# Optimization experiments

Hardware: AMD Instinct MI355X
Metric: run time of the kernel (lower is better)

The kernel has to match this reference:

```python
"""One conditioned hybrid decoder layer: parallel stick-breaking attention and multi-head latent attention branches.

Inputs:
  x          (BATCH, SEQ, D_MODEL) float32 residual stream
  c          (BATCH, D_MODEL) float32 per-sequence conditioning vector
  positions  (BATCH, SEQ) int32 token positions (rotary phase of the MLA branch)
  per-layer parameters stacked on a leading DEPTH axis, final norm gain (D_MODEL,)
Output:
  (BATCH, SEQ, D_MODEL) final-RMSNormed residual stream.

Per layer: h = adaLN(RMSNorm(x), c); one combined input projection of h is split into
stick-breaking q/k/v + SiLU gate, MLA q-latent / kv-latent / shared rotary key + SiLU gate,
and two per-channel sigmoid merge gates. Each branch output is SiLU-gated, projected to
D_MODEL, the two branches are merged by their sigmoid gates, passed through one output
projection and added to the residual through the adaLN gate.
"""
import math
import jax, jax.numpy as jnp
from jax import lax
import numpy as np

D_MODEL = 1024
BATCH = 4
SEQ = 4096
DEPTH = 1

SB_HEADS = 8
SB_HEAD_DIM = 64
SB_WIDTH = SB_HEADS * SB_HEAD_DIM
MLA_HEADS = 8
MLA_NOPE_DIM = 64
MLA_ROPE_DIM = 32
MLA_V_DIM = 64
MLA_Q_RANK = 384
MLA_KV_RANK = 256
MLA_WIDTH = MLA_HEADS * MLA_V_DIM
MLA_QK_DIM = MLA_NOPE_DIM + MLA_ROPE_DIM

Q_BLOCK = 128
ROPE_BASE = 10000.0
EPS = 1e-6

SPLITS = (SB_WIDTH, SB_WIDTH, SB_WIDTH, SB_WIDTH,
          MLA_Q_RANK, MLA_KV_RANK, MLA_ROPE_DIM, MLA_WIDTH,
          D_MODEL, D_MODEL)
IN_WIDTH = int(sum(SPLITS))
SPLIT_POINTS = tuple(int(v) for v in np.cumsum(SPLITS)[:-1])


def rmsnorm(x, g):
    xf = x.astype(jnp.float32)
    y = xf * lax.rsqrt(jnp.mean(xf * xf, axis=-1, keepdims=True) + EPS)
    return (y * g.astype(jnp.float32)).astype(x.dtype)


def rope(x, positions):
    r = x.shape[-1]
    inv_freq = ROPE_BASE ** (-jnp.arange(0, r, 2, dtype=jnp.float32) / r)
    ang = positions.astype(jnp.float32)[:, :, None, None] * inv_freq
    cos, sin = jnp.cos(ang), jnp.sin(ang)
    xf = x.astype(jnp.float32)
    x1, x2 = xf[..., : r // 2], xf[..., r // 2:]
    return jnp.concatenate([x1 * cos - x2 * sin, x1 * sin + x2 * cos], axis=-1)


def to_blocks(t):
    b, h, s, d = t.shape
    return t.reshape(b, h, s // Q_BLOCK, Q_BLOCK, d).transpose(2, 0, 1, 3, 4)


def from_blocks(t):
    n, b, h, q, d = t.shape
    return t.transpose(1, 2, 0, 3, 4).reshape(b, h, n * q, d)


def stick_breaking_attention(q, k, v):
    s_len = k.shape[2]
    scale = 1.0 / math.sqrt(q.shape[-1])
    key_idx = jnp.arange(s_len)

    def block(args):
        qb, i = args
        z = jnp.einsum('bhqd,bhkd->bhqk', qb, k) * scale
        q_idx = i * Q_BLOCK + jnp.arange(Q_BLOCK)
        strict = key_idx[None, :] < q_idx[:, None]
        log_one_minus = jnp.where(strict, jax.nn.log_sigmoid(-z), 0.0)
        suffix = lax.cumsum(log_one_minus, axis=3, reverse=True) - log_one_minus
        w = jnp.where(strict, jnp.exp(jax.nn.log_sigmoid(z) + suffix), 0.0)
        return jnp.einsum('bhqk,bhkd->bhqd', w, v)

    n_blk = s_len // Q_BLOCK
    out = lax.map(block, (to_blocks(q), jnp.arange(n_blk)))
    return from_blocks(out)


def latent_attention(q_nope, q_pe, k_nope, k_pe, v):
    s_len = k_nope.shape[2]
    scale = 1.0 / math.sqrt(MLA_QK_DIM)
    key_idx = jnp.arange(s_len)

    def block(args):
        qn, qp, i = args
        sc = (jnp.einsum('bhqd,bhkd->bhqk', qn, k_nope)
              + jnp.einsum('bhqr,bkr->bhqk', qp, k_pe)) * scale
        q_idx = i * Q_BLOCK + jnp.arange(Q_BLOCK)
        causal = key_idx[None, :] <= q_idx[:, None]
        p = jax.nn.softmax(jnp.where(causal, sc, -jnp.inf), axis=-1)
        return jnp.einsum('bhqk,bhkd->bhqd', p, v)

    n_blk = s_len // Q_BLOCK
    out = lax.map(block, (to_blocks(q_nope), to_blocks(q_pe), jnp.arange(n_blk)))
    return from_blocks(out)


def split_heads(t, h):
    b, s, w = t.shape
    return t.reshape(b, s, h, w // h).transpose(0, 2, 1, 3)


def merge_heads(t):
    b, h, s, d = t.shape
    return t.transpose(0, 2, 1, 3).reshape(b, s, h * d)


def setup_inputs(seed: int = 0) -> dict:
    key = jax.random.key(seed)
    ks = jax.random.split(key, 16)
    f32 = jnp.float32

    def nrm(k, shape, fan_in, mult=1.0):
        return jax.random.normal(k, shape, f32) * (mult * fan_in ** -0.5)

    x = jax.random.normal(ks[0], (BATCH, SEQ, D_MODEL), f32)
    c = jax.random.normal(ks[1], (BATCH, D_MODEL), f32)
    positions = jnp.broadcast_to(jnp.arange(SEQ, dtype=jnp.int32), (BATCH, SEQ))
    w_ada = nrm(ks[2], (DEPTH, D_MODEL, 3 * D_MODEL), D_MODEL, 0.2)
    b_ada = jax.random.normal(ks[3], (DEPTH, 3 * D_MODEL), f32) * 0.02
    norm_gain = 1.0 + 0.02 * jax.random.normal(ks[4], (DEPTH, D_MODEL), f32)
    w_in = nrm(ks[5], (DEPTH, D_MODEL, IN_WIDTH), D_MODEL)
    q_norm_gain = 1.0 + 0.02 * jax.random.normal(ks[6], (DEPTH, MLA_Q_RANK), f32)
    w_uq = nrm(ks[7], (DEPTH, MLA_Q_RANK, MLA_HEADS * MLA_QK_DIM), MLA_Q_RANK)
    kv_norm_gain = 1.0 + 0.02 * jax.random.normal(ks[8], (DEPTH, MLA_KV_RANK), f32)
    w_ukv = nrm(ks[9], (DEPTH, MLA_KV_RANK, MLA_HEADS * (MLA_NOPE_DIM + MLA_V_DIM)), MLA_KV_RANK)
    w_branch_a = nrm(ks[10], (DEPTH, SB_WIDTH, D_MODEL), SB_WIDTH)
    w_branch_b = nrm(ks[11], (DEPTH, MLA_WIDTH, D_MODEL), MLA_WIDTH)
    w_out = nrm(ks[12], (DEPTH, D_MODEL, D_MODEL), D_MODEL)
    final_norm_gain = 1.0 + 0.02 * jax.random.normal(ks[13], (D_MODEL,), f32)
    return {"x": x, "c": c, "positions": positions, "w_ada": w_ada, "b_ada": b_ada,
            "norm_gain": norm_gain, "w_in": w_in, "q_norm_gain": q_norm_gain, "w_uq": w_uq,
            "kv_norm_gain": kv_norm_gain, "w_ukv": w_ukv, "w_branch_a": w_branch_a,
            "w_branch_b": w_branch_b, "w_out": w_out, "final_norm_gain": final_norm_gain}


def reference(x, c, positions, w_ada, b_ada, norm_gain, w_in, q_norm_gain, w_uq,
              kv_norm_gain, w_ukv, w_branch_a, w_branch_b, w_out, final_norm_gain):
    b, s, _ = x.shape
    f32 = jnp.float32
    for l in range(DEPTH):
        mod = c @ w_ada[l] + b_ada[l]
        shift, scale, gate = jnp.split(mod, 3, axis=-1)
        h = rmsnorm(x, norm_gain[l]) * (1.0 + scale[:, None, :]) + shift[:, None, :]

        proj = h @ w_in[l]
        (sb_q, sb_k, sb_v, sb_z, c_q, c_kv, k_rot, mla_z, g_a, g_b) = jnp.split(proj, SPLIT_POINTS, axis=-1)

        o_a = stick_breaking_attention(split_heads(sb_q, SB_HEADS).astype(f32),
                                       split_heads(sb_k, SB_HEADS).astype(f32),
                                       split_heads(sb_v, SB_HEADS).astype(f32))
        o_a = merge_heads(o_a).astype(x.dtype)
        y_a = (o_a * jax.nn.silu(sb_z)) @ w_branch_a[l]

        q = (rmsnorm(c_q, q_norm_gain[l]) @ w_uq[l]).reshape(b, s, MLA_HEADS, MLA_QK_DIM)
        q_nope = q[..., :MLA_NOPE_DIM].astype(f32)
        q_pe = rope(q[..., MLA_NOPE_DIM:], positions)
        kv = (rmsnorm(c_kv, kv_norm_gain[l]) @ w_ukv[l]).reshape(b, s, MLA_HEADS, MLA_NOPE_DIM + MLA_V_DIM)
        k_nope = kv[..., :MLA_NOPE_DIM].astype(f32)
        v_b = kv[..., MLA_NOPE_DIM:].astype(f32)
        k_pe = rope(k_rot[:, :, None, :], positions)[:, :, 0, :]
        o_b = latent_attention(q_nope.transpose(0, 2, 1, 3), q_pe.transpose(0, 2, 1, 3),
                               k_nope.transpose(0, 2, 1, 3), k_pe, v_b.transpose(0, 2, 1, 3))
        o_b = merge_heads(o_b).astype(x.dtype)
        y_b = (o_b * jax.nn.silu(mla_z)) @ w_branch_b[l]

        merged = jax.nn.sigmoid(g_a) * y_a + jax.nn.sigmoid(g_b) * y_b
        x = x + gate[:, None, :] * (merged @ w_out[l])
    return rmsnorm(x, final_norm_gain)
```

## Files before the change

### kernel.hip

```cpp
#include <hip/hip_runtime.h>
#include <hip/hip_cooperative_groups.h>
#include <stdint.h>
#include <stdio.h>
namespace cg = cooperative_groups;
#ifndef PROBE_DUP
#define PROBE_DUP 0
#endif

#define DI __device__ __forceinline__
typedef unsigned short bf16_t;
typedef __attribute__((ext_vector_type(8))) short bf16x8;
typedef __attribute__((ext_vector_type(4))) short s16x4;
typedef __attribute__((ext_vector_type(16))) float f32x16;
typedef __attribute__((ext_vector_type(2))) float f32x2;
typedef __attribute__((ext_vector_type(2))) __bf16 bf16x2v;
typedef __attribute__((ext_vector_type(4))) unsigned u32x4;
typedef __attribute__((ext_vector_type(2))) unsigned u32x2;
typedef __attribute__((ext_vector_type(4))) float f32x4;
#define MFMA(a, b, c) __builtin_amdgcn_mfma_f32_32x32x16_bf16((a), (b), (c), 0, 0, 0)

constexpr int NTOK = 16384, SEQL = 4096, DM = 1024;
constexpr int INW = 5280, INWP = 5376;
constexpr int NTHREADS = 512;
constexpr float LOG2E = 1.4426950408889634f;
// ... 76 lines not shown
  return __builtin_bit_cast(bf16x8, p);
}
DI int crow(int reg, int h) { return (reg & 3) + 8 * (reg >> 2) + 4 * h; }
DI int opaque_tid() { int t = threadIdx.x; asm volatile("" : "+v"(t)); return t; }
DI float half_max(float v) {
  unsigned u = __float_as_uint(v);
  auto r = __builtin_amdgcn_permlane32_swap(u, u, false, false);
  return fmaxf(__uint_as_float(r[0]), __uint_as_float(r[1]));
}
DI float half_sum(float v) {
  unsigned u = __float_as_uint(v);
  auto r = __builtin_amdgcn_permlane32_swap(u, u, false, false);
  return __uint_as_float(r[0]) + __uint_as_float(r[1]);
}
DI float sigmoidf_fast(float v) { return __builtin_amdgcn_rcpf(1.f + __builtin_amdgcn_exp2f(-v * LOG2E)); }
DI float siluf_fast(float v) { return v * sigmoidf_fast(v); }

#define XB_TMO      128
#define XB_XCNT(j)  (256  + 64 * (j))
#define XB_XSUB(j)  (1280 + 64 * (j))
#define XB_XGEN(j)  (2304 + 64 * (j))
#define XB_TOP      3328
#define XB_TOPGEN   3392
#define XCD_BAR_WORDS 3456
#define XB_SPIN_CAP (1u << 18)
#define LAS __attribute__((address_space(3)))
DI unsigned xb_ld(unsigned* p)              { return __hip_atomic_load(p, __ATOMIC_RELAXED, __HIP_MEMORY_SCOPE_AGENT); }
DI unsigned xb_add(unsigned* p, unsigned v) { return __hip_atomic_fetch_add(p, v, __ATOMIC_RELAXED, __HIP_MEMORY_SCOPE_AGENT); }
DI unsigned xb_xcc_id() { return (unsigned)__builtin_amdgcn_s_getreg((3 << 11) | 20) & 0xFu; }
#define XB_SPIN(cond, bar) do { unsigned _sp = 0; while (cond) { __builtin_amdgcn_s_sleep(1); \
    if ((++_sp & 255u) == 0u) { if (xb_ld(&(bar)[XB_TMO])) break; if (_sp > XB_SPIN_CAP) { atomicAdd(&(bar)[XB_TMO], 1u); break; } } } } while (0)
struct XcdBarrier { unsigned* bar; unsigned x; volatile LAS unsigned* st; };
DI XcdBarrier xcd_barrier_post(unsigned* bar, volatile LAS unsigned* st) {
  XcdBarrier b; b.bar = bar; b.x = xb_xcc_id(); b.st = st;
  if (threadIdx.x == 0) (void)xb_add(&bar[XB_XCNT(b.x)], 1u);
  return b;
}
DI void xcd_barrier_complete(unsigned* bar, unsigned x, unsigned& nloc, unsigned& nx) {
  const unsigned G = gridDim.x * gridDim.y * gridDim.z;
  unsigned sum, cnt, mine, sp = 0u;
  for (;;) {
    sum = 0u; cnt = 0u; mine = 0u;
#pragma unroll
    for (unsigned j = 0; j < 16; ++j) { const unsigned c = xb_ld(&bar[XB_XCNT(j)]); sum += c; cnt += (c > 0u) ? 1u : 0u; mine = (j == x) ? c : mine; }
    if (sum == G) break;
    __builtin_amdgcn_s_sleep(1);
    if ((++sp & 255u) == 0u) { if (xb_ld(&bar[XB_TMO])) break; if (sp > XB_SPIN_CAP) { atomicAdd(&bar[XB_TMO], 1u); break; } }
  }
  nloc = mine > 0u ? mine : 1u; nx = cnt > 0u ? cnt : 1u;
}
DI void xcd_barrier(unsigned* bar_, volatile LAS unsigned* st_) {
  XcdBarrier b; b.bar = bar_; b.st = st_; b.x = 0;
  asm volatile("s_waitcnt vmcnt(0)" ::: "memory");
  __syncthreads();
  if (threadIdx.x == 0) {
    unsigned* bar = b.bar;
    b.x = xb_xcc_id();
    __builtin_amdgcn_s_waitcnt(0);
    unsigned nloc = b.st[0], nx = b.st[1];
    if (nloc == 0u) { xcd_barrier_complete(bar, b.x, nloc, nx); b.st[0] = nloc; b.st[1] = nx; }
    const unsigned old = xb_add(&bar[XB_XSUB(b.x)], 1u);
    const unsigned gen = old / nloc;
    if (old + 1u == (gen + 1u) * nloc) {
      __builtin_amdgcn_fence(__ATOMIC_RELEASE, "agent");
      asm volatile("s_waitcnt vmcnt(0)" ::: "memory");
      const unsigned og = xb_add(&bar[XB_TOP], 1u);
      const unsigned tg = og / nx;
      if (og + 1u == (tg + 1u) * nx) xb_add(&bar[XB_TOPGEN], 1u);
      else XB_SPIN(xb_ld(&bar[XB_TOPGEN]) == tg, bar);
      __builtin_amdgcn_fence(__ATOMIC_ACQUIRE, "agent");
      xb_add(&bar[XB_XGEN(b.x)], 1u);
      asm volatile("s_waitcnt vmcnt(0)" ::: "memory");
    } else {
      XB_SPIN(xb_ld(&bar[XB_XGEN(b.x)]) == gen, bar);
      __builtin_amdgcn_fence(__ATOMIC_ACQUIRE, "agent");
      asm volatile("s_waitcnt vmcnt(0)" ::: "memory");
    }
  }
  __syncthreads();
}

constexpr int GSTR = 72;
constexpr int GBUF = 128 * GSTR;
constexpr int SMEM_BYTES = 131072 + 4096;

constexpr int G8_HT = 128 * 64;
DI int lds_byte(int r, int c) { const int st = (r >> 4) * 2 + (c >> 5), rr = r & 15, cc = c & 31, ob = rr * 64 + cc * 2; return st * 1024 + (ob ^ (((ob >> 9) & 1) << 5)); }
DI void stage_rc(int b, int& R, int& C) { const int st = b / 1024, sb = b % 1024, swz = sb ^ (((sb >> 9) & 1) << 5); R = (st >> 1) * 16 + swz / 64; C = (st & 1) * 32 + (swz % 64) / 2; }

DI void gemm8_tile(const bf16_t* __restrict__ A, const bf16_t* __restrict__ Bt, const int K, bf16_t* shm, f32x4 (&acc)[2][2][4][2]) {
  const int tid = opaque_tid();
  const int wid = tid >> 6, lane = tid & 63, wr = wid >> 2, wc = wid & 3, fr = lane & 15, fq = lane >> 4;
  const int swz = (fr * 64 + fq * 16) ^ ((fr >> 3) << 5);
  const char* aRd = (const char*)shm + swz + wr * 8192;
  const char* bRd = (const char*)shm + 65536 + swz + wc * 4096;
  int sr0, sc0, sr1, sc1;
  stage_rc(tid * 16, sr0, sc0);
  stage_rc(tid * 16 + 8192, sr1, sc1);
  const unsigned so0 = (unsigned)(sr0 * K + sc0) * 2u, so1 = (unsigned)(sr1 * K + sc1) * 2u;
  char* const stw = (char*)shm + __builtin_amdgcn_readfirstlane(tid & ~63) * 16;
  const char* const Ab = (const char*)A;
  const char* const Bb = (const char*)Bt;
#define SA(b, h) (((b) * 2 + (h)) * 16384)
#define SB(b, h) ((4 + (b) * 2 + (h)) * 16384)
#define STAGE(P, BASE, br, kt) do { const char* g_ = (BASE) + ((long)(br) * K + (long)(kt) * 64) * 2;                        \
    __builtin_amdgcn_global_load_lds((const unsigned*)(g_ + so0), (unsigned*)(stw + (P)), 16, 0, 0);                          \
    __builtin_amdgcn_global_load_lds((const unsigned*)(g_ + so1), (unsigned*)(stw + (P) + 8192), 16, 0, 0); } while (0)
#define LDA(dst, b, h) _Pragma("unroll") for (int m = 0; m < 4; ++m) _Pragma("unroll") for (int k = 0; k < 2; ++k) \
    dst[m][k] = *reinterpret_cast<const bf16x8*>(aRd + ((b) * 2 + (h)) * 16384 + (m * 2 + k) * 1024)
#define LDB(dst, b, h) _Pragma("unroll") for (int n = 0; n < 2; ++n) _Pragma("unroll") for (int k = 0; k < 2; ++k) \
    dst[n][k] = *reinterpret_cast<const bf16x8*>(bRd + ((b) * 2 + (h)) * 16384 + (n * 2 + k) * 1024)
#define MMA(ai, bj, At_, Bt_) do { __builtin_amdgcn_s_setprio(1);                                                          \
    _Pragma("unroll") for (int m = 0; m < 4; ++m) _Pragma("unroll") for (int n = 0; n < 2; ++n) _Pragma("unroll") for (int k = 0; k < 2; ++k) \
      acc[ai][bj][m][n] = __builtin_amdgcn_mfma_f32_16x16x32_bf16(At_[m][k], Bt_[n][k], acc[ai][bj][m][n], 0, 0, 0);       \
    __builtin_amdgcn_s_setprio(0); } while (0)
#define WAIT_V(n) asm volatile("s_waitcnt vmcnt(" #n ")" ::: "memory")
#define WAIT_L(n) asm volatile("s_waitcnt lgkmcnt(" #n ")" ::: "memory")
#define BAR __builtin_amdgcn_s_barrier()
#define SCHED __builtin_amdgcn_sched_barrier(0)
  bf16x8 At[4][2], B0[2][2], B1[2][2];
  const int nt = K / 64;
  STAGE(SB(0, 0), Bb, 0, 0); STAGE(SA(0, 0), Ab, 0, 0);
  STAGE(SB(0, 1), Bb, 128, 0); STAGE(SA(0, 1), Ab, 128, 0);
  if (wr == 1) BAR;
  WAIT_V(4); BAR;
  STAGE(SB(1, 0), Bb, 0, 1); STAGE(SA(1, 0), Ab, 0, 1); STAGE(SB(1, 1), Bb, 128, 1);
  WAIT_V(6); BAR;
  for (int t = 0; t < nt - 2; t += 2) {
    LDB(B0, 0, 0); SCHED; LDA(At, 0, 0); STAGE(SA(1, 1), Ab, 128, t + 1);
    WAIT_L(8); BAR; WAIT_L(0); MMA(0, 0, At, B0); BAR; SCHED;
    LDB(B1, 0, 1); STAGE(SB(0, 0), Bb, 0, t + 2);
    BAR; WAIT_L(0); MMA(0, 1, At, B1); BAR;
    LDA(At, 0, 1); STAGE(SA(0, 0), Ab, 0, t + 2);
    BAR; WAIT_L(0); MMA(1, 0, At, B0); BAR; SCHED;
    STAGE(SB(0, 1), Bb, 128, t + 2);
    WAIT_V(6); BAR; MMA(1, 1, At, B1); BAR;
    LDB(B0, 1, 0); SCHED; LDA(At, 1, 0); STAGE(SA(0, 1), Ab, 128, t + 2);
    WAIT_L(8); BAR; WAIT_L(0); MMA(0, 0, At, B0); BAR; SCHED;
    LDB(B1, 1, 1); STAGE(SB(1, 0), Bb, 0, t + 3);
    BAR; WAIT_L(0); MMA(0, 1, At, B1); BAR;
    LDA(At, 1, 1); STAGE(SA(1, 0), Ab, 0, t + 3);
    BAR; WAIT_L(0); MMA(1, 0, At, B0); BAR; SCHED;
    STAGE(SB(1, 1), Bb, 128, t + 3);
    WAIT_V(6); BAR; MMA(1, 1, At, B1); BAR;
  }
  { LDB(B0, 0, 0); LDA(At, 0, 0); STAGE(SA(1, 1), Ab, 128, nt - 1);
    BAR; WAIT_L(0); MMA(0, 0, At, B0); BAR;
    LDB(B1, 0, 1); BAR; WAIT_L(0); MMA(0, 1, At, B1); BAR;
    LDA(At, 0, 1); WAIT_V(4); BAR; WAIT_L(0); MMA(1, 0, At, B0); MMA(1, 1, At, B1); BAR; }
  { LDB(B0, 1, 0); LDA(At, 1, 0); WAIT_V(2); BAR; WAIT_L(0); MMA(0, 0, At, B0); BAR;
    LDB(B1, 1, 1); WAIT_V(0); BAR; WAIT_L(0); MMA(0, 1, At, B1); BAR;
    LDA(At, 1, 1); BAR; WAIT_L(0); MMA(1, 0, At, B0); MMA(1, 1, At, B1); BAR; }
  if (wr == 0) BAR;
#undef SA
#undef SB
#undef STAGE
#undef LDA
#undef LDB
#undef MMA
#undef WAIT_V
#undef WAIT_L
#undef BAR
#undef SCHED
}


DI void zero_acc8(f32x4 (&acc)[2][2][4][2]) {
#pragma unroll
  for (int a = 0; a < 2; ++a)
#pragma unroll
    for (int b = 0; b < 2; ++b)
#pragma unroll
      for (int m = 0; m < 4; ++m)
#pragma unroll
        for (int n = 0; n < 2; ++n) acc[a][b][m][n] = f32x4{0.f, 0.f, 0.f, 0.f};
}

constexpr int CSTR = 132;
DI void accq_to_lds(const f32x4 (&q)[4][2], float* sC) {
  const int tid = opaque_tid(), wid = tid >> 6, lane = tid & 63, wr = wid >> 2, wc = wid & 3, fr = lane & 15, fq = lane >> 4;
#pragma unroll
  for (int m = 0; m < 4; ++m)
#pragma unroll
    for (int n = 0; n < 2; ++n)
#pragma unroll
      for (int j = 0; j < 4; ++j) sC[(wr * 64 + m * 16 + fq * 4 + j) * CSTR + wc * 32 + n * 16 + fr] = q[m][n][j];
}
template <class F>
DI void epi_rows(const float* sC, F f) {
  const int tx = opaque_tid();
#pragma unroll
  for (int i = 0; i < 4; ++i) {
    const int c = tx + 512 * i, row = c >> 4, cc = (c & 15) * 8;
    const float4 a = *(const float4*)(sC + row * CSTR + cc), b = *(const float4*)(sC + row * CSTR + cc + 4);
    const float v[8] = {a.x, a.y, a.z, a.w, b.x, b.y, b.z, b.w};
    f(i, row, cc, v);
  }
}
DI void store8(bf16_t* p, const float (&v)[8]) { *(bf16x8*)p = pack8(v[0], v[1], v[2], v[3], v[4], v[5], v[6], v[7]); }
DI void epi_vt(const float* sC, bf16_t* VT, int m0, int head0, int c0, int ncol_log2) {
  const int b = m0 >> 12, s0 = m0 & 4095;
  const int nitems = 16 << ncol_log2;
  for (int c = opaque_tid(); c < nitems; c += 512) {
    const int col = c & ((1 << ncol_log2) - 1), rc = c >> ncol_log2;
    float v[8];
#pragma unroll
    for (int j = 0; j < 8; ++j) v[j] = sC[(rc * 8 + j) * CSTR + c0 + col];
    const int head = head0 + (col >> 6), d = col & 63;
    store8(VT + ((size_t)((b * 8 + head) * 64 + d)) * SEQL + s0 + rc * 8, v);
  }
}
DI void rope8(const float* sC, const float* ROPE, int tok, int row, int cc, float (&v)[8]) {
  const float* pr = sC + row * CSTR + (cc ^ 16);
  const bool upper = (cc & 16) != 0;
  const int f0 = cc & 15;
  const float* tb = ROPE + (size_t)tok * 32;
#pragma unroll
  for (int j = 0; j < 8; ++j) {
    const float o = pr[j], cs = tb[f0 + j], sn = tb[16 + f0 + j];
    v[j] = upper ? (o * sn + v[j] * cs) : (v[j] * cs - o * sn);
  }
}

DI void wconv_unit(const float* __restrict__ src, int Nsrc, int K, bf16_t* __restrict__ dst, const float* __restrict__ gain, int ng, int kg, int mode, float* tile, const int tid) {
  {
    const int k = tid >> 2, cq = tid & 3;
    const int n = ng * 64 + cq * 16;
    int sc = n;
    if (mode == 1) { sc = (n < 2688) ? n : (n < 5248 ? n + 32 : (n < 5280 ? n - 2560 : -1)); }
    const int kk = kg * 64 + k;
    float4 v[4];
    if (sc >= 0) {
      const float* sp = src + (size_t)kk * Nsrc + sc;
#pragma unroll
      for (int i = 0; i < 4; ++i) v[i] = *(const float4*)(sp + 4 * i);
      if (gain) { const float g = gain[kk];
#pragma unroll
        for (int i = 0; i < 4; ++i) { v[i].x *= g; v[i].y *= g; v[i].z *= g; v[i].w *= g; } }
    } else {
#pragma unroll
      for (int i = 0; i < 4; ++i) v[i] = make_float4(0.f, 0.f, 0.f, 0.f);
    }
    float* tp = tile + k * 65 + cq * 16;
#pragma unroll
    for (int i = 0; i < 4; ++i) { tp[4 * i] = v[i].x; tp[4 * i + 1] = v[i].y; tp[4 * i + 2] = v[i].z; tp[4 * i + 3] = v[i].w; }
  }
  __syncthreads();
  {
    const int n = tid >> 2, kc = tid & 3;
    float o[16];
#pragma unroll
    for (int j = 0; j < 16; ++j) o[j] = tile[(kc * 16 + j) * 65 + n];
    bf16_t* dp = dst + (size_t)(ng * 64 + n) * K + kg * 64 + kc * 16;
    *(bf16x8*)dp = pack8(o[0], o[1], o[2], o[3], o[4], o[5], o[6], o[7]);
    *(bf16x8*)(dp + 8) = pack8(o[8], o[9], o[10], o[11], o[12], o[13], o[14], o[15]);
  }
  __syncthreads();
}

DI void phase_prep(const Params& p, char* smem) {
  if (blockIdx.x == 0 && threadIdx.x < 16) { p.counter()[threadIdx.x] = 0; }
  for (int i = blockIdx.x * NTHREADS + threadIdx.x; i < 2 * NTOK; i += gridDim.x * NTHREADS) p.SSQ()[i] = 0.f;
  const int half = threadIdx.x >> 8, tid = threadIdx.x & 255;
  constexpr int U_MOD = 96 * 4, U_WIN = 84 * 16, U_WUQ = 12 * 6, U_WUKV = 16 * 4, U_WA = 16 * 8, U_WB = 16 * 8, U_WO = 16 * 16, U_ROPE = 1024;
  constexpr int U_TOTAL = U_MOD + U_ROPE + U_WIN + U_WUQ + U_WUKV + U_WA + U_WB + U_WO;
  float* tile = (float*)smem + half * (64 * 65 + 64);
  for (int up = blockIdx.x; up < U_TOTAL / 2; up += gridDim.x) {
    int v = 2 * up + half;
    if (v < U_MOD) {
      const int cg32 = v >> 2, kq = v & 3, n0 = cg32 * 32;
// ... 86 lines not shown
      for (int i = 0; i < 2; ++i) {
        const int e = 8 * (lane + 64 * i);
        const float4 g0 = *(const float4*)(gs + e), g1 = *(const float4*)(gs + e + 4);
        const float4 s0 = *(const float4*)(sh + e), s1 = *(const float4*)(sh + e + 4);
        *(bf16x8*)(p.Hb() + (size_t)row * DM + e) =
            pack8(v[2 * i].x * rn * g0.x + s0.x, v[2 * i].y * rn * g0.y + s0.y, v[2 * i].z * rn * g0.z + s0.z, v[2 * i].w * rn * g0.w + s0.w,
                  v[2 * i + 1].x * rn * g1.x + s1.x, v[2 * i + 1].y * rn * g1.y + s1.y, v[2 * i + 1].z * rn * g1.z + s1.z, v[2 * i + 1].w * rn * g1.w + s1.w);
      }
    }
  }
  __syncthreads();
}

DI void g1_epi(const Params& p, const float* sC, const int m0, const int n0, const int ct, const bool do_ssq) {
    if (ct < 4) {
      epi_rows(sC, [&](int, int row, int cc, const float (&v)[8]) {
        float o[8];
#pragma unroll
        for (int j = 0; j < 8; ++j) o[j] = v[j] * QS_SCALE;
        store8(p.Qsb() + (size_t)(m0 + row) * 512 + n0 + cc, o); });
    } else if (ct < 8) {
      epi_rows(sC, [&](int, int row, int cc, const float (&v)[8]) { store8(p.Ksb() + (size_t)(m0 + row) * 512 + n0 - 512 + cc, v); });
    } else if (ct < 12) {
      epi_vt(sC, p.VTsb(), m0, (n0 - 1024) >> 6, 0, 7);
    } else if (ct < 16) {
      epi_rows(sC, [&](int, int row, int cc, const float (&v)[8]) {
        float o[8];
#pragma unroll
        for (int j = 0; j < 8; ++j) o[j] = siluf_fast(v[j]);
        store8(p.Zsb() + (size_t)(m0 + row) * 512 + n0 - 1536 + cc, o); });
    } else if (ct < 19) {
      epi_rows(sC, [&](int, int row, int cc, const float (&v)[8]) {
        store8(p.CQ() + (size_t)(m0 + row) * 384 + n0 - 2048 + cc, v);
        float q = 0.f;
#pragma unroll
        for (int j = 0; j < 8; ++j) q += v[j] * v[j];
        q += __shfl_xor(q, 1); q += __shfl_xor(q, 2); q += __shfl_xor(q, 4); q += __shfl_xor(q, 8);
        if (do_ssq && (threadIdx.x & 15) == 0) atomicAdd(p.SSQ() + m0 + row, q); });
    } else if (ct < 21) {
      epi_rows(sC, [&](int, int row, int cc, const float (&v)[8]) {
        store8(p.CKV() + (size_t)(m0 + row) * 256 + n0 - 2432 + cc, v);
        float q = 0.f;
#pragma unroll
        for (int j = 0; j < 8; ++j) q += v[j] * v[j];
        q += __shfl_xor(q, 1); q += __shfl_xor(q, 2); q += __shfl_xor(q, 4); q += __shfl_xor(q, 8);
        if (do_ssq && (threadIdx.x & 15) == 0) atomicAdd(p.SSQ() + NTOK + m0 + row, q); });
    } else if (ct < 25) {
      epi_rows(sC, [&](int, int row, int cc, const float (&v)[8]) {
        float o[8];
#pragma unroll
        for (int j = 0; j < 8; ++j) o[j] = siluf_fast(v[j]);
        store8(p.Zmla() + (size_t)(m0 + row) * 512 + n0 - 2688 + cc, o); });
    } else if (ct < 33) {
      epi_rows(sC, [&](int, int row, int cc, const float (&v)[8]) {
        float o[8];
#pragma unroll
        for (int j = 0; j < 8; ++j) o[j] = sigmoidf_fast(v[j]);
        store8(p.GA() + (size_t)(m0 + row) * 1024 + n0 - 3200 + cc, o); });
    } else if (ct < 41) {
      epi_rows(sC, [&](int, int row, int cc, const float (&v)[8]) {
        float o[8];
#pragma unroll
        for (int j = 0; j < 8; ++j) o[j] = sigmoidf_fast(v[j]);
        store8(p.GB() + (size_t)(m0 + row) * 1024 + n0 - 4224 + cc, o); });
    } else {
      epi_rows(sC, [&](int, int row, int cc, const float (&v)[8]) {
        if (cc < 32) {
          float o[8];
#pragma unroll
          for (int j = 0; j < 8; ++j) o[j] = v[j];
          rope8(sC, p.ROPE(), m0 + row, row, cc, o);
          store8(p.KPE() + (size_t)(m0 + row) * 32 + cc, o);
        } });
    }
}

DI void g1_tile(const Params& p, char* smem, const int rt, const int ct2, const bool do_ssq) {
  bf16_t* shm = (bf16_t*)smem;
  float* sC = (float*)smem;
  const int m0 = rt * 256, n0 = ct2 * 256;
  f32x4 acc[2][2][4][2];
  zero_acc8(acc);
  gemm8_tile(p.Hb() + (size_t)m0 * DM, p.WinT() + (size_t)n0 * DM, DM, shm, acc);
#pragma unroll
  for (int ai = 0; ai < 2; ++ai)
#pragma unroll
    for (int bj = 0; bj < 2; ++bj) {
      __syncthreads();
      accq_to_lds(acc[ai][bj], sC);
      __syncthreads();
      g1_epi(p, sC, m0 + ai * 128, n0 + bj * 128, ct2 * 2 + bj, do_ssq);
    }
  __syncthreads();
}

constexpr int G1_NCT = 20;
DI void phase_g1(const Params& p, char* smem, bool do_ssq = true) {
  const int xq = blockIdx.x & 7, lb = blockIdx.x >> 3, nlb = gridDim.x >> 3;
  const bool xmap = (gridDim.x & 7) == 0;
  for (int t = xmap ? lb : (int)blockIdx.x; t < (xmap ? 8 * G1_NCT : 64 * G1_NCT); t += (xmap ? nlb : (int)gridDim.x)) {
    int rt, ct2;
    if (xmap) { ct2 = t >> 3; rt = 8 * xq + (t & 7); } else { rt = t / G1_NCT; ct2 = t % G1_NCT; }
    g1_tile(p, smem, rt, ct2, do_ssq);
  }
}

DI void g2_epi_q(const Params& p, const float* sC, const float* rsq, const int m0, const int n0) {
  epi_rows(sC, [&](int, int row, int cc, const float (&v)[8]) {
    const int col = n0 + cc;
    float o[8];
#pragma unroll
    for (int j = 0; j < 8; ++j) o[j] = v[j];
    if (((col >> 5) % 3) == 2) rope8(sC, p.ROPE(), m0 + row, row, cc, o);
    const float sc = rsq[row] * QM_SCALE;
#pragma unroll
    for (int j = 0; j < 8; ++j) o[j] *= sc;
    store8(p.Qmla() + (size_t)(m0 + row) * 768 + col, o);
  });
}
DI void g2_epi_kv(const Params& p, const float* sC, const float* rsq, const int m0, const int head) {
  epi_rows(sC, [&](int, int row, int cc, const float (&v)[8]) {
    if (cc < 64) {
      const float sc = rsq[row];
      float o[8];
#pragma unroll
      for (int j = 0; j < 8; ++j) o[j] = v[j] * sc;
      store8(p.Knope() + (size_t)(m0 + row) * 512 + head * 64 + cc, o);
    } });
  const int b = m0 >> 12, s0 = m0 & 4095;
  for (int c = opaque_tid(); c < 1024; c += 512) {
    const int col = c & 63, rc = c >> 6;
    float v[8];
#pragma unroll
    for (int j = 0; j < 8; ++j) v[j] = sC[(rc * 8 + j) * CSTR + 64 + col] * rsq[rc * 8 + j];
    store8(p.VTmla() + ((size_t)((b * 8 + head) * 64 + col)) * SEQL + s0 + rc * 8, v);
  }
}

DI void g2_tile(const Params& p, char* smem, const bool isq, const int rt, const int ct) {
  bf16_t* shm = (bf16_t*)smem;
  float* sC = (float*)smem;
  float* rs = (float*)(smem + 131072);
  const int m0 = rt * 256, n0 = ct * 256;
  f32x4 acc[2][2][4][2];
  zero_acc8(acc);
  if (isq) {
    if (threadIdx.x < 256) rs[threadIdx.x] = __builtin_amdgcn_rsqf(p.SSQ()[m0 + threadIdx.x] * (1.f / 384.f) + EPSN);
    gemm8_tile(p.CQ() + (size_t)m0 * 384, p.WuqT() + (size_t)n0 * 384, 384, shm, acc);
#pragma unroll
    for (int ai = 0; ai < 2; ++ai)
#pragma unroll
      for (int bj = 0; bj < 2; ++bj) {
        __syncthreads();
        accq_to_lds(acc[ai][bj], sC);
        __syncthreads();
        g2_epi_q(p, sC, rs + ai * 128, m0 + ai * 128, n0 + bj * 128);
      }
  } else {
    if (threadIdx.x < 256) rs[threadIdx.x] = __builtin_amdgcn_rsqf(p.SSQ()[NTOK + m0 + threadIdx.x] * (1.f / 256.f) + EPSN);
    gemm8_tile(p.CKV() + (size_t)m0 * 256, p.WukvT() + (size_t)n0 * 256, 256, shm, acc);
#pragma unroll
    for (int ai = 0; ai < 2; ++ai)
#pragma unroll
      for (int bj = 0; bj < 2; ++bj) {
        __syncthreads();
        accq_to_lds(acc[ai][bj], sC);
        __syncthreads();
        g2_epi_kv(p, sC, rs + ai * 128, m0 + ai * 128, ct * 2 + bj);
      }
  }
  __syncthreads();
}

DI void phase_g2(const Params& p, char* smem) {
  const int xq = blockIdx.x & 7, lb = blockIdx.x >> 3, nlb = gridDim.x >> 3;
  if ((gridDim.x & 7) == 0 && nlb == 32) {
    if (lb < 8) { g1_tile(p, smem, 8 * xq + lb, G1_NCT, false); return; }
    const int v = lb - 8;
    g2_tile(p, smem, true, 8 * xq + (v & 7), v >> 3);
    g2_tile(p, smem, false, 8 * xq + (v & 7), v >> 3);
    if (lb < 16) { const int v2 = 24 + v; g2_tile(p, smem, false, 8 * xq + (v2 & 7), v2 >> 3); }
  } else {
    for (int tt = blockIdx.x; tt < 64 + 192 + 256; tt += gridDim.x) {
      if (tt < 64) g1_tile(p, smem, tt, G1_NCT, false);
      else if (tt < 256) { const int v = tt - 64; g2_tile(p, smem, true, v / 3, v % 3); }
      else { const int v = tt - 256; g2_tile(p, smem, false, v >> 2, v & 3); }
    }
  }
}

constexpr int VSTR = 68;

template <bool MLA>
DI void attn_item(const Params& p, int b, int h, int qb, char* smem) {
  constexpr int DK = MLA ? 96 : 64;
  constexpr int KSTR = MLA ? 104 : 72;
  constexpr int NKS = DK / 16;
  bf16_t* sK = (bf16_t*)smem;
  bf16_t* sV = sK + 2 * 64 * KSTR;
  const int tid = threadIdx.x, lane = tid & 63, w = tid >> 6, r = lane & 31, hh = lane >> 5;
  const int tokb = b * SEQL;
  const int tok0 = tokb + qb * 256;
  const int qw = qb * 256 + w * 32;

  bf16x8 qf[NKS];
  {
    const bf16_t* qptr = MLA ? (p.Qmla() + (size_t)(tok0 + w * 32 + r) * 768 + h * 96 + hh * 8) : (p.Qsb() + (size_t)(tok0 + w * 32 + r) * 512 + h * 64 + hh * 8);
#pragma unroll
    for (int ks = 0; ks < NKS; ++ks) qf[ks] = *(const bf16x8*)(qptr + ks * 16);
  }
  bf16x8 tf[2];
  if (!MLA) {
#pragma unroll
    for (int st = 0; st < 2; ++st)
#pragma unroll
      for (int e = 0; e < 8; ++e) { const int j = 16 * st + 8 * (e >> 2) + 4 * hh + (e & 3); tf[st][e] = (j >= r) ? (short)0x3F80 : (short)0; }
  }

  f32x16 oacc[2];
#pragma unroll
  for (int i = 0; i < 16; ++i) { oacc[0][i] = 0.f; oacc[1][i] = 0.f; }
  float carry = 0.f;
  float mrun = 0.f, lrun = 0.f;

  const bf16_t* Kg = MLA ? p.Knope() : p.Ksb();
  const bf16_t* VTg = (MLA ? p.VTmla() : p.VTsb()) + (size_t)((b * 8 + h) * 64) * SEQL;
  const int nt = 4 * qb + 4;

  uint4 xk0, xv0, xp, yk0, yv0, yp;
  xp = make_uint4(0, 0, 0, 0); yp = xp;
  const int prow = tid >> 3, pch = tid & 7;
  const bf16_t* kgp = Kg + (size_t)(tokb + prow) * 512 + h * 64 + pch * 8;
  const bf16_t* vgp = VTg + (size_t)prow * SEQL + pch * 8;
  const bf16_t* pgp = p.KPE() + (size_t)(tokb + ((tid & 255) >> 2)) * 32 + (tid & 3) * 8;
#define ATT_GLOAD(P, kt_)                                                          \
  {                                                                                \
    const int kt__ = (kt_);                                                        \
    P##k0 = *(const uint4*)(kgp + (size_t)(kt__ * 64) * 512);                      \
    P##v0 = *(const uint4*)(vgp + kt__ * 64);                                      \
    if (MLA && tid < 256) P##p = *(const uint4*)(pgp + (size_t)(kt__ * 64) * 32);  \
  }
#define ATT_SWRITE(P, buf_)                                                        \
  {                                                                                \
    bf16_t* dK = sK + (buf_) * 64 * KSTR;                                          \
    bf16_t* dV = sV + (buf_) * 64 * VSTR;                                          \
    *(uint4*)(dK + prow * KSTR + pch * 8) = P##k0;                                 \
    uint2* dv0 = (uint2*)(dV + prow * VSTR + pch * 8);                             \
    dv0[0] = make_uint2(P##v0.x, P##v0.y); dv0[1] = make_uint2(P##v0.z, P##v0.w);  \
    if (MLA && tid < 256) *(uint4*)(dK + (tid >> 2) * KSTR + 64 + (tid & 3) * 8) = P##p; \
  }
#define ATT_KT(i_) (MLA ? (i_) : (nt - 1 - (i_)))

  ATT_GLOAD(x, ATT_KT(0));
  ATT_GLOAD(y, ATT_KT(1));
  ATT_SWRITE(x, 0);
  __syncthreads();
  bool alive = true;
  for (int it0 = 0; alive; it0 += 2) {
#pragma unroll
   for (int half = 0; half < 2; ++half) {
    const int it = it0 + half;
    const int kt = ATT_KT(it);
    const int cur = half;
    const bool more = (it + 1 < nt);
// ... 252 lines not shown
  const int txo2 = opaque_tid();
#pragma unroll
  for (int i = 0; i < 4; ++i) {
    const int c = txo2 + 512 * i, row = c >> 4, cc = (c & 15) * 8;
    const u32x4 g = gq[i];
    const u32x4 yv = yq[i];
    const float4 a = *(const float4*)(sC + row * CSTR + cc), b = *(const float4*)(sC + row * CSTR + cc + 4);
    u32x4 o;
    o[0] = pk2(__uint_as_float(yv[0] << 16) + a.x * __uint_as_float(g[0] << 16), __uint_as_float(yv[0] & 0xffff0000u) + a.y * __uint_as_float(g[0] & 0xffff0000u));
    o[1] = pk2(__uint_as_float(yv[1] << 16) + a.z * __uint_as_float(g[1] << 16), __uint_as_float(yv[1] & 0xffff0000u) + a.w * __uint_as_float(g[1] & 0xffff0000u));
    o[2] = pk2(__uint_as_float(yv[2] << 16) + b.x * __uint_as_float(g[2] << 16), __uint_as_float(yv[2] & 0xffff0000u) + b.y * __uint_as_float(g[2] & 0xffff0000u));
    o[3] = pk2(__uint_as_float(yv[3] << 16) + b.z * __uint_as_float(g[3] << 16), __uint_as_float(yv[3] & 0xffff0000u) + b.w * __uint_as_float(g[3] & 0xffff0000u));
    *(u32x4*)(p.MERGED() + (size_t)(m0 + row) * 1024 + n0 + cc) = o;
  }
}
DI void phase_g3(const Params& p, char* smem) {
  bf16_t* shm = (bf16_t*)smem;
  float* sC = (float*)smem;
  const int xq = blockIdx.x & 7, lb = blockIdx.x >> 3, nlb = gridDim.x >> 3;
  const bool xmap = (gridDim.x & 7) == 0;
  for (int t = xmap ? lb : (int)blockIdx.x; t < (xmap ? 32 : 256); t += (xmap ? nlb : (int)gridDim.x)) {
    const int rt = xmap ? (8 * xq + (t & 7)) : (t >> 2), ct = xmap ? (t >> 3) : (t & 3);
    const int m0 = rt * 256, n0 = ct * 256;
    f32x4 acc[2][2][4][2];
    zero_acc8(acc);
    gemm8_tile(p.OAg() + (size_t)m0 * 512, p.WaT() + (size_t)n0 * 512, 512, shm, acc);
#pragma unroll
    for (int ai = 0; ai < 2; ++ai)
#pragma unroll
      for (int bj = 0; bj < 2; ++bj) {
        u32x4 gq[4];
        g3_pre_a(p, m0 + ai * 128, n0 + bj * 128, gq);
        __syncthreads();
        accq_to_lds(acc[ai][bj], sC);
        __syncthreads();
        g3_epi_a(p, sC, m0 + ai * 128, n0 + bj * 128, gq);
      }
    __syncthreads();
    zero_acc8(acc);
    gemm8_tile(p.OBg() + (size_t)m0 * 512, p.WbT() + (size_t)n0 * 512, 512, shm, acc);
#pragma unroll
    for (int ai = 0; ai < 2; ++ai)
#pragma unroll
      for (int bj = 0; bj < 2; ++bj) {
        u32x4 gq[4], yq[4];
        g3_pre_b(p, m0 + ai * 128, n0 + bj * 128, gq, yq);
        __syncthreads();
        accq_to_lds(acc[ai][bj], sC);
        __syncthreads();
        g3_epi_b(p, sC, m0 + ai * 128, n0 + bj * 128, gq, yq);
      }
    __syncthreads();
  }
}

DI void g4_pre(const Params& p, const int m0, const int n0, float4 (&xq)[8]) {
  const int txo = opaque_tid();
#pragma unroll
  for (int i = 0; i < 4; ++i) {
    const int c = txo + 512 * i, row = c >> 4, cc = (c & 15) * 8;
    const size_t go = (size_t)(m0 + row) * 1024 + n0 + cc;
    xq[2 * i] = *(const float4*)(p.x + go); xq[2 * i + 1] = *(const float4*)(p.x + go + 4);
  }
}
DI void g4_epi(const Params& p, const float* sC, const float* gt, const int m0, const int n0, const float4 (&xq)[8]) {
  const int txo = opaque_tid();
#pragma unroll
  for (int i = 0; i < 4; ++i) {
    const int c = txo + 512 * i, row = c >> 4, cc = (c & 15) * 8;
    const size_t go = (size_t)(m0 + row) * 1024 + n0 + cc;
    const float4 x0 = xq[2 * i], x1 = xq[2 * i + 1];
    const float4 a = *(const float4*)(sC + row * CSTR + cc), b = *(const float4*)(sC + row * CSTR + cc + 4);
    const float4 g0 = *(const float4*)(gt + cc), g1 = *(const float4*)(gt + cc + 4);
    float4 o0, o1;
    o0.x = x0.x + g0.x * a.x; o0.y = x0.y + g0.y * a.y; o0.z = x0.z + g0.z * a.z; o0.w = x0.w + g0.w * a.w;
    o1.x = x1.x + g1.x * b.x; o1.y = x1.y + g1.y * b.y; o1.z = x1.z + g1.z * b.z; o1.w = x1.w + g1.w * b.w;
    *(float4*)(p.out + go) = o0;
    *(float4*)(p.out + go + 4) = o1;
  }
}
DI void phase_g4(const Params& p, char* smem) {
  bf16_t* shm = (bf16_t*)smem;
  float* sC = (float*)smem;
  float* rs = (float*)(smem + 131072);
  const int xq = blockIdx.x & 7, lb = blockIdx.x >> 3, nlb = gridDim.x >> 3;
  const bool xmap = (gridDim.x & 7) == 0;
  for (int t = xmap ? lb : (int)blockIdx.x; t < (xmap ? 32 : 256); t += (xmap ? nlb : (int)gridDim.x)) {
    const int rt = xmap ? (8 * xq + (t & 7)) : (t >> 2), ct = xmap ? (t >> 3) : (t & 3);
    const int m0 = rt * 256, n0 = ct * 256;
    f32x4 acc[2][2][4][2];
    zero_acc8(acc);
    if (threadIdx.x < 256) rs[threadIdx.x] = mod_get(p.MOD(), m0 >> 12, 2048 + n0 + threadIdx.x);
    gemm8_tile(p.MERGED() + (size_t)m0 * 1024, p.WoT() + (size_t)n0 * 1024, 1024, shm, acc);
#pragma unroll
    for (int ai = 0; ai < 2; ++ai)
#pragma unroll
      for (int bj = 0; bj < 2; ++bj) {
        float4 xq[8];
        g4_pre(p, m0 + ai * 128, n0 + bj * 128, xq);
        __syncthreads();
        accq_to_lds(acc[ai][bj], sC);
        __syncthreads();
        g4_epi(p, sC, rs + bj * 128, m0 + ai * 128, n0 + bj * 128, xq);
      }
    __syncthreads();
  }
}

DI void phase_final(const Params& p) {
  const int lane = threadIdx.x & 63, w = threadIdx.x >> 6;
  const int gw = blockIdx.x * 8 + w, nw = gridDim.x * 8;
  for (int row = gw; row < NTOK; row += nw) {
    float* xr = p.out + (size_t)row * DM;
    float4 v[4];
    float ss = 0.f;
#pragma unroll
    for (int i = 0; i < 4; ++i) {
      v[i] = *(const float4*)(xr + 4 * (lane + 64 * i));
      ss += v[i].x * v[i].x + v[i].y * v[i].y + v[i].z * v[i].z + v[i].w * v[i].w;
    }
#pragma unroll
    for (int o = 32; o >= 1; o >>= 1) ss += __shfl_xor(ss, o);
    const float rn = __builtin_amdgcn_rsqf(ss * (1.f / DM) + EPSN);
#pragma unroll
    for (int i = 0; i < 4; ++i) {
      const int e = 4 * (lane + 64 * i);
      const float4 g = *(const float4*)(p.fgain + e);
      float4 o;
      o.x = v[i].x * rn * g.x; o.y = v[i].y * rn * g.y; o.z = v[i].z * rn * g.z; o.w = v[i].w * rn * g.w;
      *(float4*)(xr + e) = o;
    }
  }
}

template <int PH>
__global__ void __launch_bounds__(NTHREADS, 2) mega_kernel(Params p) {
  __shared__ __attribute__((aligned(16))) char smem[SMEM_BYTES];
  if (PH < 0) {
    if (p.ws == nullptr) cg::this_grid().sync();
    volatile LAS unsigned* xst = (volatile LAS unsigned*)(smem + SMEM_BYTES - 32);
    if (threadIdx.x == 0) { xst[0] = 0u; xst[1] = 0u; }
    __syncthreads();
    (void)xcd_barrier_post(p.bar(), xst);
    phase_prep(p, smem); xcd_barrier(p.bar(), (volatile LAS unsigned*)(smem + SMEM_BYTES - 32));
#if PROBE_DUP == 4
    phase_prep(p, smem); xcd_barrier(p.bar(), (volatile LAS unsigned*)(smem + SMEM_BYTES - 32));
#endif
    phase_h(p, smem); xcd_barrier(p.bar(), (volatile LAS unsigned*)(smem + SMEM_BYTES - 32));
#if PROBE_DUP == 5
    phase_h(p, smem); xcd_barrier(p.bar(), (volatile LAS unsigned*)(smem + SMEM_BYTES - 32));
#endif
    phase_g1(p, smem); xcd_barrier(p.bar(), (volatile LAS unsigned*)(smem + SMEM_BYTES - 32));
#if PROBE_DUP == 1
    phase_g1(p, smem, false); xcd_barrier(p.bar(), (volatile LAS unsigned*)(smem + SMEM_BYTES - 32));
#endif
    phase_g2(p, smem); xcd_barrier(p.bar(), (volatile LAS unsigned*)(smem + SMEM_BYTES - 32));
#if PROBE_DUP == 8
    phase_g2(p, smem); xcd_barrier(p.bar(), (volatile LAS unsigned*)(smem + SMEM_BYTES - 32));
#endif
    phase_attn(p, smem, 0, 0); xcd_barrier(p.bar(), (volatile LAS unsigned*)(smem + SMEM_BYTES - 32));
#if PROBE_DUP == 2
    phase_attn(p, smem, 8, 1); xcd_barrier(p.bar(), (volatile LAS unsigned*)(smem + SMEM_BYTES - 32));
#endif
#if PROBE_DUP == 3
    phase_attn(p, smem, 8, 2); xcd_barrier(p.bar(), (volatile LAS unsigned*)(smem + SMEM_BYTES - 32));
#endif
    phase_g3(p, smem); xcd_barrier(p.bar(), (volatile LAS unsigned*)(smem + SMEM_BYTES - 32));
// ... 64 lines not shown
```

Before: 635.6 us.

## Double-buffer GEMM epilogue staging and rebalance phase-2 tile assignment

Adds a two-buffer epilogue helper that writes the next accumulator quadrant to a second LDS staging area while the current quadrant's epilogue runs. This cuts the number of barriers per tile and overlaps LDS writes with global stores, at the cost of more LDS, since the rsqrt scratch moves to a higher offset. It also moves the extra KV tiles in phase 2 from blocks 8-15 onto the blocks that run the single G1 tail tile, to even out per-block work.

```diff
diff --git a/kernel.hip b/kernel.hip
--- a/kernel.hip
+++ b/kernel.hip
@@ -182,7 +182,8 @@
 
 constexpr int GSTR = 72;
 constexpr int GBUF = 128 * GSTR;
-constexpr int SMEM_BYTES = 131072 + 4096;
+constexpr int RS_OFF = 135168;
+constexpr int SMEM_BYTES = RS_OFF + 4096;
 
 constexpr int G8_HT = 128 * 64;
 DI int lds_byte(int r, int c) { const int st = (r >> 4) * 2 + (c >> 5), rr = r & 15, cc = c & 31, ob = rr * 64 + cc * 2; return st * 1024 + (ob ^ (((ob >> 9) & 1) << 5)); }
@@ -286,6 +287,25 @@
 #pragma unroll
       for (int j = 0; j < 4; ++j) sC[(wr * 64 + m * 16 + fq * 4 + j) * CSTR + wc * 32 + n * 16 + fr] = q[m][n][j];
 }
+constexpr int SC2_OFF = 128 * CSTR;
+template <class EPI>
+DI void tile_epilogue2(const f32x4 (&acc)[2][2][4][2], float* sC, EPI epi) {
+  __syncthreads();
+  accq_to_lds(acc[0][0], sC);
+  __syncthreads();
+  accq_to_lds(acc[0][1], sC + SC2_OFF);
+  epi(0, sC);
+  __syncthreads();
+  accq_to_lds(acc[1][0], sC);
+  epi(1, sC + SC2_OFF);
+  __syncthreads();
+  accq_to_lds(acc[1][1], sC + SC2_OFF);
+  epi(2, sC);
+  __syncthreads();
+  epi(3, sC + SC2_OFF);
+  __syncthreads();
+}
+
 template <class F>
 DI void epi_rows(const float* sC, F f) {
   const int tx = opaque_tid();
@@ -538,16 +558,8 @@
   f32x4 acc[2][2][4][2];
   zero_acc8(acc);
   gemm8_tile(p.Hb() + (size_t)m0 * DM, p.WinT() + (size_t)n0 * DM, DM, shm, acc);
-#pragma unroll
-  for (int ai = 0; ai < 2; ++ai)
-#pragma unroll
-    for (int bj = 0; bj < 2; ++bj) {
-      __syncthreads();
-      accq_to_lds(acc[ai][bj], sC);
-      __syncthreads();
-      g1_epi(p, sC, m0 + ai * 128, n0 + bj * 128, ct2 * 2 + bj, do_ssq);
-    }
-  __syncthreads();
+  tile_epilogue2(acc, sC, [&](const int qd, const float* sq) {
+    g1_epi(p, sq, m0 + (qd >> 1) * 128, n0 + (qd & 1) * 128, ct2 * 2 + (qd & 1), do_ssq); });
 }
 
 constexpr int G1_NCT = 20;
@@ -596,34 +608,20 @@
 DI void g2_tile(const Params& p, char* smem, const bool isq, const int rt, const int ct) {
   bf16_t* shm = (bf16_t*)smem;
   float* sC = (float*)smem;
-  float* rs = (float*)(smem + 131072);
+  float* rs = (float*)(smem + RS_OFF);
   const int m0 = rt * 256, n0 = ct * 256;
   f32x4 acc[2][2][4][2];
   zero_acc8(acc);
   if (isq) {
     if (threadIdx.x < 256) rs[threadIdx.x] = __builtin_amdgcn_rsqf(p.SSQ()[m0 + threadIdx.x] * (1.f / 384.f) + EPSN);
     gemm8_tile(p.CQ() + (size_t)m0 * 384, p.WuqT() + (size_t)n0 * 384, 384, shm, acc);
-#pragma unroll
-    for (int ai = 0; ai < 2; ++ai)
-#pragma unroll
-      for (int bj = 0; bj < 2; ++bj) {
-        __syncthreads();
-        accq_to_lds(acc[ai][bj], sC);
-        __syncthreads();
-        g2_epi_q(p, sC, rs + ai * 128, m0 + ai * 128, n0 + bj * 128);
-      }
+    tile_epilogue2(acc, sC, [&](const int qd, const float* sq) {
+      g2_epi_q(p, sq, rs + (qd >> 1) * 128, m0 + (qd >> 1) * 128, n0 + (qd & 1) * 128); });
   } else {
     if (threadIdx.x < 256) rs[threadIdx.x] = __builtin_amdgcn_rsqf(p.SSQ()[NTOK + m0 + threadIdx.x] * (1.f / 256.f) + EPSN);
     gemm8_tile(p.CKV() + (size_t)m0 * 256, p.WukvT() + (size_t)n0 * 256, 256, shm, acc);
-#pragma unroll
-    for (int ai = 0; ai < 2; ++ai)
-#pragma unroll
-      for (int bj = 0; bj < 2; ++bj) {
-        __syncthreads();
-        accq_to_lds(acc[ai][bj], sC);
-        __syncthreads();
-        g2_epi_kv(p, sC, rs + ai * 128, m0 + ai * 128, ct * 2 + bj);
-      }
+    tile_epilogue2(acc, sC, [&](const int qd, const float* sq) {
+      g2_epi_kv(p, sq, rs + (qd >> 1) * 128, m0 + (qd >> 1) * 128, ct * 2 + (qd & 1)); });
   }
   __syncthreads();
 }
@@ -631,11 +629,15 @@
 DI void phase_g2(const Params& p, char* smem) {
   const int xq = blockIdx.x & 7, lb = blockIdx.x >> 3, nlb = gridDim.x >> 3;
   if ((gridDim.x & 7) == 0 && nlb == 32) {
-    if (lb < 8) { g1_tile(p, smem, 8 * xq + lb, G1_NCT, false); return; }
+    if (lb < 8) {
+      g1_tile(p, smem, 8 * xq + lb, G1_NCT, false);
+      const int v2 = 24 + lb;
+      g2_tile(p, smem, false, 8 * xq + (v2 & 7), v2 >> 3);
+      return;
+    }
     const int v = lb - 8;
     g2_tile(p, smem, true, 8 * xq + (v & 7), v >> 3);
     g2_tile(p, smem, false, 8 * xq + (v & 7), v >> 3);
-    if (lb < 16) { const int v2 = 24 + v; g2_tile(p, smem, false, 8 * xq + (v2 & 7), v2 >> 3); }
   } else {
     for (int tt = blockIdx.x; tt < 64 + 192 + 256; tt += gridDim.x) {
       if (tt < 64) g1_tile(p, smem, tt, G1_NCT, false);
@@ -1054,7 +1056,7 @@
 DI void phase_g4(const Params& p, char* smem) {
   bf16_t* shm = (bf16_t*)smem;
   float* sC = (float*)smem;
-  float* rs = (float*)(smem + 131072);
+  float* rs = (float*)(smem + RS_OFF);
   const int xq = blockIdx.x & 7, lb = blockIdx.x >> 3, nlb = gridDim.x >> 3;
   const bool xmap = (gridDim.x & 7) == 0;
   for (int t = xmap ? lb : (int)blockIdx.x; t < (xmap ? 32 : 256); t += (xmap ? nlb : (int)gridDim.x)) {
```

After: 626.6 us. No clear change (-1.4%).
